# Kernel tuning notes

Hardware: AMD Instinct MI355X
Metric: run time of the kernel (lower is better)

Reference implementation:

```python
import jax, jax.numpy as jnp
from jax import lax
import numpy as np

D_MODEL = 1024
BATCH = 16
SEQ = 256
DEPTH = 2
DEC_BATCH = 2
DEC_SEQ = 2048
PAST_LEN = 256

GRID_W = 64
EPS = 1e-6
N_AB = (DEPTH + 1) // 2
N_C = DEPTH // 2
MLA_HEADS = 8
Q_RANK = 256
KV_RANK = 256
NOPE_DIM = 64
ROPE_DIM = 32
V_DIM = 64
ROPE_THETA = 10000.0
Q_BLOCK = 128
SSD_HEADS = 8
SSD_GROUPS = 2
SSD_HPG = SSD_HEADS // SSD_GROUPS
SSD_HEAD_DIM = 64
SSD_STATE = 128
D_SSD = SSD_HEADS * SSD_HEAD_DIM
CONV_W = 5
CONV_CH = D_SSD + 2 * SSD_GROUPS * SSD_STATE
CHUNK = 128
IN_SPLITS = (Q_RANK, KV_RANK, ROPE_DIM, D_SSD, CONV_CH, SSD_HEADS, SSD_HEADS)
IN_AB = sum(IN_SPLITS)
OUT_AB = MLA_HEADS * V_DIM + D_SSD
POOL_WINDOWS = (2, 4, 8, 16)
POOL_GC = D_MODEL // len(POOL_WINDOWS)
D_FF = ((8 * D_MODEL + 3 * 256 - 1) // (3 * 256)) * 256


def rmsnorm(x, g):
    xf = x.astype(jnp.float32)
    y = xf * lax.rsqrt(jnp.mean(xf * xf, axis=-1, keepdims=True) + EPS)
    return (y * g.astype(jnp.float32)).astype(x.dtype)


def split_last(x, sizes):
    idx = np.cumsum(np.array(sizes))[:-1].tolist()
    return jnp.split(x, idx, axis=-1)


def modulation(cvec, w_mod, b_mod):
    m = jnp.expand_dims(jax.nn.silu(cvec) @ w_mod + b_mod, -2)
    return split_last(m, (D_MODEL,) * 6)


def modulate(x, g, shift, scale):
    return rmsnorm(x, g) * (1 + scale) + shift


def axial_rope_tables(n_tokens):
    rows = n_tokens // GRID_W
    row = jnp.repeat(jnp.arange(rows, dtype=jnp.float32), GRID_W)
    col = jnp.tile(jnp.arange(GRID_W, dtype=jnp.float32), rows)
    half = ROPE_DIM // 2
    inv_freq = jnp.power(ROPE_THETA, -jnp.arange(0, half, 2, dtype=jnp.float32) / half)
    ang = jnp.concatenate([row[:, None] * inv_freq, col[:, None] * inv_freq], axis=-1)
    return jnp.cos(ang), jnp.sin(ang)


def apply_rope(x, cos, sin):
    xf = x.astype(jnp.float32)
    x1, x2 = xf[..., : ROPE_DIM // 2], xf[..., ROPE_DIM // 2:]
    return jnp.concatenate([x1 * cos - x2 * sin, x1 * sin + x2 * cos], axis=-1).astype(x.dtype)


def ab_project(h, w_in, q_norm, w_uq, kv_norm):
    b, L, _ = h.shape
    cq, ckv, k_pe, z, xbc, dt_f, dt_b = split_last(h @ w_in, IN_SPLITS)
    q = (rmsnorm(cq, q_norm) @ w_uq).reshape(b, L, MLA_HEADS, NOPE_DIM + ROPE_DIM)
    return q[..., :NOPE_DIM], q[..., NOPE_DIM:], rmsnorm(ckv, kv_norm), k_pe, z, xbc, dt_f, dt_b


def mla_expand_kv(ckv_n, w_ukv):
    b, L, _ = ckv_n.shape
    kv = (ckv_n @ w_ukv).reshape(b, L, MLA_HEADS, NOPE_DIM + V_DIM)
    return kv[..., :NOPE_DIM], kv[..., NOPE_DIM:]


def mla_attend(q_nope, q_pe, k_nope, k_pe, v):
    b, lq, h, _ = q_nope.shape
    nb = lq // Q_BLOCK
    scale = (NOPE_DIM + ROPE_DIM) ** -0.5

    def block(qs):
        qn, qp = qs
        s = jnp.einsum('bqhd,bkhd->bhqk', qn, k_nope) + jnp.einsum('bqhr,bkr->bhqk', qp, k_pe)
        p = jax.nn.softmax(s.astype(jnp.float32) * scale, axis=-1)
        return jnp.einsum('bhqk,bkhd->bqhd', p.astype(v.dtype), v)

    qn_b = q_nope.reshape(b, nb, Q_BLOCK, h, NOPE_DIM).transpose(1, 0, 2, 3, 4)
    qp_b = q_pe.reshape(b, nb, Q_BLOCK, h, ROPE_DIM).transpose(1, 0, 2, 3, 4)
    out = lax.map(block, (qn_b, qp_b))
    return out.transpose(1, 0, 2, 3, 4).reshape(b, lq, h * V_DIM)


def dwconv_centred(x, w, bias):
    y = lax.conv_general_dilated(x, w[:, None, :], window_strides=(1,),
                                 padding=[(CONV_W // 2, CONV_W // 2)],
                                 dimension_numbers=('NWC', 'WIO', 'NWC'),
                                 feature_group_count=x.shape[-1])
    return y + bias


def ssd_chunked(x, dt, A, Bm, Cm, h0):
    b, L, g, hg, p = x.shape
    n = Bm.shape[-1]
    nc = L // CHUNK
    f32 = jnp.float32
    dtf = dt.astype(f32)
    xdt = (x.astype(f32) * dtf[..., None]).reshape(b, nc, CHUNK, g, hg, p)
    a = (dtf * A.astype(f32)).reshape(b, nc, CHUNK, g, hg)
    Bc = Bm.astype(f32).reshape(b, nc, CHUNK, g, n)
    Cc = Cm.astype(f32).reshape(b, nc, CHUNK, g, n)
    acum = jnp.cumsum(a, axis=2)
    seg = acum[:, :, :, None] - acum[:, :, None, :]
    lower = jnp.tril(jnp.ones((CHUNK, CHUNK), dtype=bool))[:, :, None, None]
    decay = jnp.where(lower, jnp.exp(jnp.where(lower, seg, 0.0)), 0.0)
    cb = jnp.einsum('bcign,bcjgn->bcijg', Cc, Bc)
    y_diag = jnp.einsum('bcijg,bcijgh,bcjghp->bcighp', cb, decay, xdt)
    decay_end = jnp.exp(acum[:, :, -1:] - acum)
    chunk_states = jnp.einsum('bcjgn,bcjgh,bcjghp->bcghpn', Bc, decay_end, xdt)
    chunk_decay = jnp.exp(acum[:, :, -1])

    def step(h, inp):
        s, d = inp
        return d[..., None, None] * h + s, h

    h_final, h_prev = lax.scan(step, h0.astype(f32),
                               (jnp.moveaxis(chunk_states, 1, 0), jnp.moveaxis(chunk_decay, 1, 0)))
    h_prev = jnp.moveaxis(h_prev, 0, 1)
    y_off = jnp.einsum('bcign,bcghpn,bcigh->bcighp', Cc, h_prev, jnp.exp(acum))
    y = (y_diag + y_off).reshape(b, L, g, hg, p)
    return y.astype(x.dtype), h_final.astype(x.dtype)


def ssd_mixer(z, xbc, dt_f, dt_b, conv_w, conv_b, dt_bias_f, dt_bias_b, a_log_f, a_log_b,
              d_skip, norm_g, h0_f, h0_b):
    b, L, _ = z.shape
    xbc = jax.nn.silu(dwconv_centred(xbc, conv_w, conv_b))
    xs, Bm, Cm = split_last(xbc, (D_SSD, SSD_GROUPS * SSD_STATE, SSD_GROUPS * SSD_STATE))
    xs = xs.reshape(b, L, SSD_GROUPS, SSD_HPG, SSD_HEAD_DIM)
    Bm = Bm.reshape(b, L, SSD_GROUPS, SSD_STATE)
    Cm = Cm.reshape(b, L, SSD_GROUPS, SSD_STATE)

    def run_dir(dt_raw, dt_bias, a_log, h0, reverse):
        dt = jax.nn.softplus((dt_raw + dt_bias).astype(jnp.float32)).reshape(b, L, SSD_GROUPS, SSD_HPG)
        A = -jnp.exp(a_log.astype(jnp.float32)).reshape(SSD_GROUPS, SSD_HPG)
        xd, dd, Bd, Cd = xs, dt, Bm, Cm
        if reverse:
            xd, dd, Bd, Cd = jnp.flip(xd, 1), jnp.flip(dd, 1), jnp.flip(Bd, 1), jnp.flip(Cd, 1)
        y, hN = ssd_chunked(xd, dd, A, Bd, Cd,
                            h0.reshape(b, SSD_GROUPS, SSD_HPG, SSD_HEAD_DIM, SSD_STATE))
        if reverse:
            y = jnp.flip(y, 1)
        return y, hN.reshape(b, SSD_HEADS, SSD_HEAD_DIM, SSD_STATE)

    y_f, h_f = run_dir(dt_f, dt_bias_f, a_log_f, h0_f, False)
    y_b, h_b = run_dir(dt_b, dt_bias_b, a_log_b, h0_b, True)
    y = y_f + y_b + d_skip.reshape(SSD_GROUPS, SSD_HPG)[..., None] * xs
    y = y.reshape(b, L, D_SSD) * jax.nn.silu(z)
    y = rmsnorm(y.reshape(b, L, SSD_GROUPS, D_SSD // SSD_GROUPS),
                norm_g.reshape(SSD_GROUPS, D_SSD // SSD_GROUPS)).reshape(b, L, D_SSD)
    return y, h_f, h_b


def pool_mixer(h, w_pool, pool_scale):
    b, L, d = h.shape
    hf = h.astype(jnp.float32)
    cs = jnp.concatenate([jnp.zeros((b, 1, d), jnp.float32), jnp.cumsum(hf, axis=1)], axis=1)
    t = np.arange(L)
    outs = []
    for gi, w in enumerate(POOL_WINDOWS):
        lo = np.clip(t - w // 2, 0, L)
        hi = np.clip(t + w // 2, 0, L)
        cnt = jnp.asarray((hi - lo).astype(np.float32))[None, :, None]
        csg = cs[..., gi * POOL_GC:(gi + 1) * POOL_GC]
        mean = (jnp.take(csg, jnp.asarray(hi), axis=1) - jnp.take(csg, jnp.asarray(lo), axis=1)) / cnt
        outs.append(mean - hf[..., gi * POOL_GC:(gi + 1) * POOL_GC])
    pooled = jnp.stack(outs, axis=2).astype(h.dtype)
    out = jnp.einsum('blgc,gcd->blgd', pooled, w_pool).reshape(b, L, d)
    return out * pool_scale


def swiglu(h, w_gate, w_up, w_down):
    return (jax.nn.silu(h @ w_gate) * (h @ w_up)) @ w_down


def setup_inputs(seed: int = 0) -> dict:
    key = jax.random.key(seed)
    ks = jax.random.split(key, 40)
    nrm = jax.random.normal
    D = D_MODEL
    dt0 = jnp.exp(jax.random.uniform(ks[14], (N_AB, SSD_HEADS), minval=np.log(1e-3), maxval=np.log(1e-1)))
    dt1 = jnp.exp(jax.random.uniform(ks[15], (N_AB, SSD_HEADS), minval=np.log(1e-3), maxval=np.log(1e-1)))
    return {
        "x_prompt": nrm(ks[0], (BATCH, SEQ, D), jnp.float32),
        "x_sample": nrm(ks[1], (DEC_BATCH, DEC_SEQ, D), jnp.float32),
        "c": nrm(ks[2], (DEC_BATCH, D), jnp.float32),
        "cache_mla_ckv": nrm(ks[3], (DEC_BATCH, N_AB, PAST_LEN, KV_RANK), jnp.float32),
        "cache_mla_krope": nrm(ks[4], (DEC_BATCH, N_AB, PAST_LEN, ROPE_DIM), jnp.float32),
        "state_ssd_fwd": 0.1 * nrm(ks[5], (DEC_BATCH, N_AB, SSD_HEADS, SSD_HEAD_DIM, SSD_STATE), jnp.float32),
        "state_ssd_bwd": 0.1 * nrm(ks[6], (DEC_BATCH, N_AB, SSD_HEADS, SSD_HEAD_DIM, SSD_STATE), jnp.float32),
        "c_ctx": nrm(ks[7], (D,), jnp.float32),
        "w_mod": 0.5 * D ** -0.5 * nrm(ks[8], (DEPTH, D, 6 * D), jnp.float32),
        "b_mod": 0.01 * nrm(ks[9], (DEPTH, 6 * D), jnp.float32),
        "norm_pre_mix": 1.0 + 0.05 * nrm(ks[10], (DEPTH, D), jnp.float32),
        "norm_post_mix": 1.0 + 0.05 * nrm(ks[11], (DEPTH, D), jnp.float32),
        "norm_pre_ffn": 1.0 + 0.05 * nrm(ks[12], (DEPTH, D), jnp.float32),
        "norm_post_ffn": 1.0 + 0.05 * nrm(ks[13], (DEPTH, D), jnp.float32),
        "w_in_ab": D ** -0.5 * nrm(ks[16], (N_AB, D, IN_AB), jnp.float32),
        "q_norm": 1.0 + 0.05 * nrm(ks[17], (N_AB, Q_RANK), jnp.float32),
# ... rest of the reference not shown
```

## Files before the change

### kernel.hip

```cpp
#include <hip/hip_runtime.h>
#include <hip/hip_cooperative_groups.h>
#include <stdint.h>
#include <stdio.h>
namespace cg = cooperative_groups;

#ifndef SINGLE_LAUNCH
#define SINGLE_LAUNCH 1
#endif

typedef __attribute__((ext_vector_type(8))) short bf16x8;
typedef __attribute__((ext_vector_type(4))) float f32x4;
typedef unsigned short bf16_t;

#define DEVI __device__ __forceinline__

constexpr size_t OFF_WIN   = 0;
constexpr size_t OFF_WUQ   = OFF_WIN   + (size_t)2176*1024*2;
constexpr size_t OFF_WUKV  = OFF_WUQ   + (size_t)768*256*2;
constexpr size_t OFF_WOUT  = OFF_WUKV  + (size_t)1024*256*2;
constexpr size_t OFF_WPOOL = OFF_WOUT  + (size_t)1024*1024*2;
constexpr size_t OFF_WGU   = OFF_WPOOL + (size_t)4*256*256*2;
constexpr size_t OFF_WDN   = OFF_WGU   + (size_t)2*5632*1024*2;
constexpr size_t OFF_MOD   = OFF_WDN   + (size_t)2*1024*2816*2;
constexpr size_t OFF_R1    = OFF_MOD   + (size_t)2*3*6144*4;
// ... 3 lines not shown
constexpr size_t OFF_Q     = OFF_CAT   + (size_t)8192*1024*2;
constexpr size_t OFF_KN    = OFF_Q     + (size_t)8192*768*2;
constexpr size_t OFF_VT    = OFF_KN    + (size_t)8704*512*2;
constexpr size_t OFF_CQN   = OFF_VT    + (size_t)8704*512*2;
constexpr size_t OFF_CKV   = OFF_CQN   + (size_t)8192*256*2;
constexpr size_t OFF_KPE   = OFF_CKV   + (size_t)8704*256*2;
constexpr size_t OFF_XS    = OFF_KPE   + (size_t)8704*32*2;
constexpr size_t OFF_XST   = OFF_XS    + (size_t)8192*512*2;
constexpr size_t OFF_BM    = OFF_XST   + (size_t)8192*512*2;
constexpr size_t OFF_BT    = OFF_BM    + (size_t)8192*256*2;
constexpr size_t OFF_CM    = OFF_BT    + (size_t)8192*256*2;
constexpr size_t OFF_DTV   = OFF_CM    + (size_t)8192*256*2;
constexpr size_t OFF_CUM   = OFF_DTV   + (size_t)2*8192*8*4;
constexpr size_t OFF_TOT   = OFF_CUM   + (size_t)2*8192*8*4;
constexpr size_t OFF_BAR   = OFF_TOT   + 4096;
constexpr size_t OFF_END   = OFF_BAR   + 16384;

constexpr size_t OUT_CKV = 8388608, OUT_KR = 9437184, OUT_SF = 9568256, OUT_SB = 10616832;

struct P {
  const float *x_prompt, *x_sample, *c, *cache_ckv, *cache_kr, *st_f, *st_b, *c_ctx;
  const float *w_mod, *b_mod, *n_pre_mix, *n_post_mix, *n_pre_ffn, *n_post_ffn;
  const float *w_in, *q_norm, *w_uq, *kv_norm, *w_ukv, *conv_w, *conv_b, *dtb_f, *dtb_b, *alog_f, *alog_b;
  const float *ssd_d, *ssd_norm, *w_out, *pool_w, *pool_scale, *w_gate, *w_up, *w_down;
  float* out;
  char* ws;
};

#define WSB(off) ((bf16_t*)(p.ws + (off)))
#define WSF(off) ((float*)(p.ws + (off)))

// ... 11 lines not shown
}
DEVI float silu(float x) { return x / (1.f + __expf(-x)); }
DEVI float wave_sum(float v) {
#pragma unroll
  for (int o = 32; o > 0; o >>= 1) v += __shfl_xor(v, o, 64);
  return v;
}
DEVI f32x4 mfma16(bf16x8 a, bf16x8 b, f32x4 c) { return __builtin_amdgcn_mfma_f32_16x16x32_bf16(a, b, c, 0, 0, 0); }

DEVI float rope_freq(int m) { return exp2f(-(float)m * 1.6609640474436813f); }
DEVI void fast_sincos(float ang, float& sn, float& cs) {
  float rev = ang * 0.15915494309189535f;
  rev -= rintf(rev);
  sn = __builtin_amdgcn_sinf(rev);
  cs = __builtin_amdgcn_cosf(rev);
}
DEVI int opaque_tid() { int t = threadIdx.x; asm volatile("" : "+v"(t)); return t; }
DEVI int swz_tile(int t, int T) {
  int q = T >> 3, r = T & 7, x = t & 7, off = t >> 3;
  return (x < r ? x * (q + 1) : r * (q + 1) + (x - r) * q) + off;
}

__shared__ __attribute__((aligned(16))) char g_smem[73728];
#define NOINL __device__ __forceinline__

constexpr int LDT = 72;
constexpr int TILE_E = 128 * LDT;

template <class Epi>
DEVI void gemm_tile(const bf16_t* __restrict__ A, int lda, const bf16_t* __restrict__ B, int ldb, int K,
// ... 246 lines not shown
    const int nn = id >> 3, kc = id & 7;
    const int n = n0 + nn;
    uint4 pk;
    pk.x = pack2(tile[(kc * 8 + 0) * 65 + nn], tile[(kc * 8 + 1) * 65 + nn]);
    pk.y = pack2(tile[(kc * 8 + 2) * 65 + nn], tile[(kc * 8 + 3) * 65 + nn]);
    pk.z = pack2(tile[(kc * 8 + 4) * 65 + nn], tile[(kc * 8 + 5) * 65 + nn]);
    pk.w = pack2(tile[(kc * 8 + 6) * 65 + nn], tile[(kc * 8 + 7) * 65 + nn]);
    int drow = n;
    if (mode == 1) drow = (n >> 4) * 32 + (n & 15);
    else if (mode == 2) drow = (n >> 4) * 32 + 16 + (n & 15);
    *(uint4*)(dst + (size_t)drow * K + k0 + kc * 8) = pk;
  }
  __syncthreads();
}

template <bool UPD, bool MOD, bool FIRST>
DEVI void rowop(const P& p, const float* msrc, const float* wpost, int gate_idx, const float* wpre, int shift_idx,
                int scale_idx, int layer_g, int layer_m) {
  const int lane = threadIdx.x & 63, wave = threadIdx.x >> 6;
  const float* modg = WSF(OFF_MOD) + (size_t)layer_g * 3 * 6144;
  const float* modm = WSF(OFF_MOD) + (size_t)layer_m * 3 * 6144;
  bf16_t* hbuf = WSB(OFF_H);
  for (int r = blockIdx.x * 4 + wave; r < 8192; r += gridDim.x * 4) {
    const int v = r < 4096 ? 0 : 1 + ((r - 4096) >> 11);
    const float* mvg = modg + v * 6144;
    const float* mvm = modm + v * 6144;
    const float* xin = FIRST ? (r < 4096 ? p.x_prompt + (size_t)r * 1024 : p.x_sample + (size_t)(r - 4096) * 1024)
                             : p.out + (size_t)r * 1024;
    float4 x[4];
#pragma unroll
    for (int i = 0; i < 4; ++i) x[i] = *(const float4*)(xin + lane * 4 + 256 * i);
    if (UPD) {
      float4 m[4];
      float ss = 0.f;
#pragma unroll
      for (int i = 0; i < 4; ++i) {
        m[i] = *(const float4*)(msrc + (size_t)r * 1024 + lane * 4 + 256 * i);
        ss += m[i].x * m[i].x + m[i].y * m[i].y + m[i].z * m[i].z + m[i].w * m[i].w;
      }
      ss = wave_sum(ss);
      const float rs = rsqrtf(ss * (1.f / 1024.f) + 1e-6f);
#pragma unroll
      for (int i = 0; i < 4; ++i) {
        const int col = lane * 4 + 256 * i;
        const float4 wp = *(const float4*)(wpost + col);
        const float4 g = *(const float4*)(mvg + gate_idx * 1024 + col);
        x[i].x += g.x * (m[i].x * rs * wp.x);
        x[i].y += g.y * (m[i].y * rs * wp.y);
        x[i].z += g.z * (m[i].z * rs * wp.z);
        x[i].w += g.w * (m[i].w * rs * wp.w);
        *(float4*)(p.out + (size_t)r * 1024 + col) = x[i];
      }
    }
    if (MOD) {
      float ss = 0.f;
#pragma unroll
      for (int i = 0; i < 4; ++i) ss += x[i].x * x[i].x + x[i].y * x[i].y + x[i].z * x[i].z + x[i].w * x[i].w;
      ss = wave_sum(ss);
      const float rs = rsqrtf(ss * (1.f / 1024.f) + 1e-6f);
#pragma unroll
      for (int i = 0; i < 4; ++i) {
        const int col = lane * 4 + 256 * i;
        const float4 wp = *(const float4*)(wpre + col);
        const float4 sh = *(const float4*)(mvm + shift_idx * 1024 + col);
        const float4 sc = *(const float4*)(mvm + scale_idx * 1024 + col);
        uint2 o;
// ... 334 lines not shown
    f32x4 sacc[4];
#pragma unroll
    for (int n = 0; n < 4; ++n) sacc[n] = (f32x4){0.f, 0.f, 0.f, 0.f};
#pragma unroll
    for (int ks = 0; ks < 3; ++ks)
#pragma unroll
      for (int n = 0; n < 4; ++n) {
        const bf16x8 a = *(const bf16x8*)(sK + (n * 16 + lr) * LDK + ks * 32 + lg * 8);
        sacc[n] = mfma16(a, qf[ks], sacc[n]);
      }
    float mx = sacc[0][0];
#pragma unroll
    for (int n = 0; n < 4; ++n)
#pragma unroll
      for (int q = 0; q < 4; ++q) mx = fmaxf(mx, sacc[n][q]);
    mx = fmaxf(mx, __shfl_xor(mx, 16, 64));
    mx = fmaxf(mx, __shfl_xor(mx, 32, 64));
    const float mnew = fmaxf(mrun, mx);
    const float alpha = __builtin_amdgcn_exp2f(mrun - mnew);
    mrun = mnew;
    float ps = 0.f;
#pragma unroll
    for (int n = 0; n < 4; ++n)
#pragma unroll
      for (int q = 0; q < 4; ++q) { const float e = __builtin_amdgcn_exp2f(sacc[n][q] - mnew); sacc[n][q] = e; ps += e; }
    lrun = lrun * alpha + ps;
#pragma unroll
    for (int i = 0; i < 4; ++i)
#pragma unroll
      for (int q = 0; q < 4; ++q) oacc[i][q] *= alpha;
#pragma unroll
    for (int ks = 0; ks < 2; ++ks) {
// ... 3 lines not shown
      pf.u[2] = pack2(sacc[2 * ks + 1][0], sacc[2 * ks + 1][1]);
      pf.u[3] = pack2(sacc[2 * ks + 1][2], sacc[2 * ks + 1][3]);
#pragma unroll
      for (int m = 0; m < 4; ++m) {
        union { bf16x8 v; uint2 h[2]; } av;
        const bf16_t* vp = sV + (m * 16 + lr) * LDV + ks * 32 + lg * 4;
        av.h[0] = *(const uint2*)(vp);
        av.h[1] = *(const uint2*)(vp + 16);
        oacc[m] = mfma16(av.v, pf.v, oacc[m]);
      }
    }
    __builtin_amdgcn_sched_barrier(0);
    AT_WRITE((kt + 1) & 1)
    __syncthreads();
  }
  lrun += __shfl_xor(lrun, 16, 64);
  lrun += __shfl_xor(lrun, 32, 64);
  const float inv = 1.f / lrun;
#pragma unroll
  for (int m = 0; m < 4; ++m) {
    uint2 o;
    o.x = pack2(oacc[m][0] * inv, oacc[m][1] * inv);
    o.y = pack2(oacc[m][2] * inv, oacc[m][3] * inv);
    *(uint2*)(WSB(OFF_CAT) + (size_t)qrow * 1024 + hh * 64 + m * 16 + lg * 4) = o;
  }
}

NOINL void ssd_y_item(const P& p, int item) {
  char* smem = g_smem;
  const int tid = opaque_tid(), lane = tid & 63, wave = tid >> 6, lr = lane & 15, lg = lane >> 4;
  const int cidx = item >> 2, half = (item >> 1) & 1, g = item & 1;
  const int r0 = cidx * 128;
  const int hh = g * 4 + wave;
  constexpr int LDC = 136, LDM = 72;
  bf16_t* sC = (bf16_t*)smem;
  bf16_t* sB = sC + 64 * LDC;
  bf16_t* sM = sB + 64 * LDC + wave * 64 * LDM;
  float* rowss = (float*)((bf16_t*)smem + 2 * 64 * LDC + 4 * 64 * LDM);
  const float* cum = WSF(OFF_CUM);
  const float* dtv = WSF(OFF_DTV);
  const int srow = tid >> 4, scol = (tid & 15) * 8;
  uint4 pb0, pb1, pb2, pb3;
  {
    const bf16_t* cs = WSB(OFF_CM) + (size_t)(r0 + half * 64 + srow) * 256 + g * 128 + scol;
    const bf16_t* bs = WSB(OFF_BM) + (size_t)(r0 + srow) * 256 + g * 128 + scol;
    const uint4 c0 = *(const uint4*)(cs), c1 = *(const uint4*)(cs + 16 * 256), c2 = *(const uint4*)(cs + 32 * 256), c3 = *(const uint4*)(cs + 48 * 256);
    const uint4 b0 = *(const uint4*)(bs), b1 = *(const uint4*)(bs + 16 * 256), b2 = *(const uint4*)(bs + 32 * 256), b3 = *(const uint4*)(bs + 48 * 256);
    pb0 = *(const uint4*)(bs + 64 * 256); pb1 = *(const uint4*)(bs + 80 * 256); pb2 = *(const uint4*)(bs + 96 * 256); pb3 = *(const uint4*)(bs + 112 * 256);
    bf16_t* wc = sC + srow * LDC + scol;
    bf16_t* wb = sB + srow * LDC + scol;
    *(uint4*)(wc) = c0; *(uint4*)(wc + 16 * LDC) = c1; *(uint4*)(wc + 32 * LDC) = c2; *(uint4*)(wc + 48 * LDC) = c3;
    *(uint4*)(wb) = b0; *(uint4*)(wb + 16 * LDC) = b1; *(uint4*)(wb + 32 * LDC) = b2; *(uint4*)(wb + 48 * LDC) = b3;
  }
  __syncthreads();
  f32x4 Y[4][4];
#pragma unroll
  for (int i = 0; i < 4; ++i)
#pragma unroll
    for (int j = 0; j < 4; ++j) Y[i][j] = (f32x4){0.f, 0.f, 0.f, 0.f};
#pragma unroll 1
  for (int jh = 0; jh < 2; ++jh) {
    if (jh == 1) {
      __syncthreads();
      bf16_t* wb = sB + srow * LDC + scol;
      *(uint4*)(wb) = pb0; *(uint4*)(wb + 16 * LDC) = pb1; *(uint4*)(wb + 32 * LDC) = pb2; *(uint4*)(wb + 48 * LDC) = pb3;
      __syncthreads();
    }
#pragma unroll 1
    for (int dir = 0; dir < 2; ++dir) {
      const bool use = dir == 0 ? (jh <= half) : (jh >= half);
      if (!use) continue;
      bf16x8 xf[2][4];
#pragma unroll
      for (int ks = 0; ks < 2; ++ks)
#pragma unroll
        for (int pt = 0; pt < 4; ++pt)
          xf[ks][pt] = *(const bf16x8*)(WSB(OFF_XST) + (size_t)(hh * 64 + pt * 16 + lr) * 8192 + r0 + jh * 64 + ks * 32 + lg * 8);
      float ci[4], cj[4][4], dj[4][4];
#pragma unroll
      for (int it = 0; it < 4; ++it) ci[it] = cum[((size_t)dir * 8192 + r0 + half * 64 + it * 16 + lr) * 8 + hh];
#pragma unroll
      for (int jt = 0; jt < 4; ++jt)
#pragma unroll
        for (int q = 0; q < 4; ++q) {
          const size_t tj = (size_t)dir * 8192 + r0 + jh * 64 + jt * 16 + lg * 4 + q;
          cj[jt][q] = cum[tj * 8 + hh];
          dj[jt][q] = dtv[tj * 8 + hh];
        }
#pragma unroll
      for (int it = 0; it < 4; ++it) {
        f32x4 cb[4];
#pragma unroll
        for (int jt = 0; jt < 4; ++jt) cb[jt] = (f32x4){0.f, 0.f, 0.f, 0.f};
#pragma unroll
        for (int ks = 0; ks < 4; ++ks) {
          const bf16x8 b = *(const bf16x8*)(sC + (it * 16 + lr) * LDC + ks * 32 + lg * 8);
#pragma unroll
          for (int jt = 0; jt < 4; ++jt) {
            const bf16x8 a = *(const bf16x8*)(sB + (jt * 16 + lr) * LDC + ks * 32 + lg * 8);
            cb[jt] = mfma16(a, b, cb[jt]);
          }
        }
        const int ti = half * 64 + it * 16 + lr;
#pragma unroll
        for (int jt = 0; jt < 4; ++jt) {
          float v[4];
#pragma unroll
          for (int q = 0; q < 4; ++q) {
            const int tj = jh * 64 + jt * 16 + lg * 4 + q;
            const bool ok = dir == 0 ? (tj <= ti) : (tj >= ti);
            v[q] = ok ? cb[jt][q] * __expf(ci[it] - cj[jt][q]) * dj[jt][q] : 0.f;
          }
          uint2 o;
          o.x = pack2(v[0], v[1]);
          o.y = pack2(v[2], v[3]);
          *(uint2*)(sM + (it * 16 + lr) * LDM + jt * 16 + lg * 4) = o;
        }
        __builtin_amdgcn_sched_barrier(0);
      }
      asm volatile("s_waitcnt lgkmcnt(0)" ::: "memory");
#pragma unroll
      for (int ks = 0; ks < 2; ++ks) {
        bf16x8 af[4];
#pragma unroll
        for (int it = 0; it < 4; ++it) af[it] = *(const bf16x8*)(sM + (it * 16 + lr) * LDM + ks * 32 + lg * 8);
#pragma unroll
        for (int it = 0; it < 4; ++it)
#pragma unroll
          for (int pt = 0; pt < 4; ++pt) Y[it][pt] = mfma16(af[it], xf[ks][pt], Y[it][pt]);
      }
      asm volatile("s_waitcnt lgkmcnt(0)" ::: "memory");
      __builtin_amdgcn_sched_barrier(0);
    }
  }
#pragma unroll 1
  for (int dir = 0; dir < 2; ++dir) {
    const bf16_t* hp = WSB(OFF_H) + ((size_t)(dir * 64 + cidx) * 8 + hh) * 8192;
    float ei[4][4];
#pragma unroll
    for (int it = 0; it < 4; ++it)
#pragma unroll
      for (int q = 0; q < 4; ++q)
        ei[it][q] = __expf(cum[((size_t)dir * 8192 + r0 + half * 64 + it * 16 + lg * 4 + q) * 8 + hh]);
#pragma unroll
    for (int pt = 0; pt < 4; ++pt) {
      bf16x8 bfr[4];
#pragma unroll
      for (int ks = 0; ks < 4; ++ks) bfr[ks] = *(const bf16x8*)(hp + (size_t)(pt * 16 + lr) * 128 + ks * 32 + lg * 8);
      f32x4 T[4];
#pragma unroll
      for (int it = 0; it < 4; ++it) T[it] = (f32x4){0.f, 0.f, 0.f, 0.f};
#pragma unroll
      for (int ks = 0; ks < 4; ++ks)
#pragma unroll
        for (int it = 0; it < 4; ++it) {
          const bf16x8 a = *(const bf16x8*)(sC + (it * 16 + lr) * LDC + ks * 32 + lg * 8);
          T[it] = mfma16(a, bfr[ks], T[it]);
        }
#pragma unroll
      for (int it = 0; it < 4; ++it)
#pragma unroll
        for (int q = 0; q < 4; ++q) Y[it][pt][q] += ei[it][q] * T[it][q];
    }
    __builtin_amdgcn_sched_barrier(0);
  }
  const float dsk = p.ssd_d[hh];
  const float* proj = WSF(OFF_R1);
#pragma unroll
  for (int i = 0; i < 4; ++i) {
#pragma unroll
    for (int q = 0; q < 4; ++q) {
      const int il = i * 16 + lg * 4 + q;
      const size_t r = (size_t)r0 + half * 64 + il;
      float ss = 0.f;
#pragma unroll
      for (int j = 0; j < 4; ++j) {
        const int ch = hh * 64 + j * 16 + lr;
        const float xs = bf2f(WSB(OFF_XS)[r * 512 + ch]);
        const float z = proj[r * 2096 + 544 + ch];
        const float y = (Y[i][j][q] + dsk * xs) * silu(z);
        Y[i][j][q] = y;
        ss += y * y;
      }
      ss += __shfl_xor(ss, 1, 64);
      ss += __shfl_xor(ss, 2, 64);
      ss += __shfl_xor(ss, 4, 64);
      ss += __shfl_xor(ss, 8, 64);
      if (lr == 0) rowss[wave * 64 + il] = ss;
    }
    __builtin_amdgcn_sched_barrier(0);
  }
  __syncthreads();
#pragma unroll
  for (int i = 0; i < 4; ++i) {
#pragma unroll
    for (int q = 0; q < 4; ++q) {
      const int il = i * 16 + lg * 4 + q;
      const size_t r = (size_t)r0 + half * 64 + il;
      const float tot = rowss[il] + rowss[64 + il] + rowss[128 + il] + rowss[192 + il];
      const float rs = rsqrtf(tot * (1.f / 256.f) + 1e-6f);
#pragma unroll
      for (int j = 0; j < 4; ++j) {
        const int ch = hh * 64 + j * 16 + lr;
        WSB(OFF_CAT)[r * 1024 + 512 + ch] = f2bf(Y[i][j][q] * rs * p.ssd_norm[ch]);
      }
    }
    __builtin_amdgcn_sched_barrier(0);
  }
  __syncthreads();
}

template <int W2>
DEVI void pool_item(const bf16_t* __restrict__ h, bf16_t* __restrict__ dst, int r, int cc) {
// ... 50 lines not shown
      TileInfo r;
      int m, n; tile_mn(t, 64, 17, m, n);
      r.m0 = m * 128; r.n0 = n * 128; r.ctx = 0;
      r.a = A + (size_t)r.m0 * 1024; r.b = B + (size_t)r.n0 * 1024;
      return r;
    },
    [&](int ctx, int row, int col, f32x4 v0, f32x4 v1) {
#pragma unroll
      for (int q = 0; q < 4; ++q) {
        if (col < 2096) proj[(size_t)(row + q) * 2096 + col] = v0[q];
        if (col + 16 < 2096) proj[(size_t)(row + q) * 2096 + col + 16] = v1[q];
      }
    });
}

NOINL void ph_gemm_f32out(const P& p, const bf16_t* A, int lda, const bf16_t* B, int ldb, int K, float* C, int N) {
  const int nN = N / 128;
  gemm_stream(64 * nN, lda, ldb, K, g_smem,
    [=](int t) {
      TileInfo r;
      int m, n; tile_mn(t, 64, nN, m, n);
      r.m0 = m * 128; r.n0 = n * 128; r.ctx = 0;
      r.a = A + (size_t)r.m0 * lda; r.b = B + (size_t)r.n0 * ldb;
      return r;
    },
    [&](int ctx, int row, int col, f32x4 v0, f32x4 v1) {
#pragma unroll
      for (int q = 0; q < 4; ++q) {
        C[(size_t)(row + q) * N + col] = v0[q];
        C[(size_t)(row + q) * N + col + 16] = v1[q];
      }
    });
}

NOINL void ph_gemm_q(const P& p) {
  bf16_t* qo = WSB(OFF_Q);
  const bf16_t* A = WSB(OFF_CQN);
  const bf16_t* B = WSB(OFF_WUQ);
  gemm_stream(64 * 6, 256, 256, 256, g_smem,
    [=](int t) {
      TileInfo r;
      int m, n; tile_mn(t, 64, 6, m, n);
      r.m0 = m * 128; r.n0 = n * 128; r.ctx = 0;
      r.a = A + (size_t)r.m0 * 256; r.b = B + (size_t)r.n0 * 256;
      return r;
// ... 62 lines not shown
    [=](int t) {
      TileInfo r;
      int m, n; tile_mn(t, 64, 44, m, n);
      r.m0 = m * 128; r.n0 = n * 128; r.ctx = 0;
      r.a = A + (size_t)r.m0 * 1024; r.b = B + (size_t)r.n0 * 1024;
      return r;
    },
    [&](int ctx, int row, int col, f32x4 v0, f32x4 v1) {
      const int oc = (col >> 5) * 16 + (col & 15);
#pragma unroll
      for (int q = 0; q < 4; ++q) gu[(size_t)(row + q) * 2816 + oc] = f2bf(silu(v0[q]) * v1[q]);
    });
}

NOINL void ph_gemm_pool(const P& p) {
  float* mix = WSF(OFF_R1);
  const bf16_t* A = WSB(OFF_CAT);
  const bf16_t* B = WSB(OFF_WPOOL);
  gemm_stream(512, 1024, 256, 256, g_smem,
    [=](int t) {
      TileInfo r;
      const int id = swz_tile(t, 512);
      const int g = id >> 7, rem = id & 127;
      r.m0 = (rem >> 1) * 128; r.n0 = (rem & 1) * 128; r.ctx = g;
      r.a = A + (size_t)r.m0 * 1024 + g * 256; r.b = B + (size_t)g * 65536 + (size_t)r.n0 * 256;
      return r;
    },
    [&](int g, int row, int col, f32x4 v0, f32x4 v1) {
      const int c0 = g * 256 + col;
      const float s0 = p.pool_scale[c0], s1 = p.pool_scale[c0 + 16];
#pragma unroll
      for (int q = 0; q < 4; ++q) {
        mix[(size_t)(row + q) * 1024 + c0] = v0[q] * s0;
        mix[(size_t)(row + q) * 1024 + c0 + 16] = v1[q] * s1;
      }
    });
}


#define XB_TMO      128
#define XB_XCNT(j)  (256  + 64 * (j))
#define XB_XSUB(j)  (1280 + 64 * (j))
#define XB_XGEN(j)  (2304 + 64 * (j))
#define XB_TOP      3328
#define XB_TOPGEN   3392
#define XCD_BAR_WORDS 3456
#define XB_SPIN_CAP (1u << 22)
#define LAS __attribute__((address_space(3)))
DEVI unsigned xb_ld(unsigned* p) { return __hip_atomic_load(p, __ATOMIC_RELAXED, __HIP_MEMORY_SCOPE_AGENT); }
// ... 77 lines not shown
#endif
        for (int t = blockIdx.x; t < 384 + 5200; t += gridDim.x) {
          if (t < 384) gemv_tile(p, t); else transpose_tile(p, t - 384);
        }
    }
  }
  if (lo <= 0 && 0 + 1 < hi) xcd_barrier(xb);
  PH(1) if (lo <= 1 && 1 < hi) {
#if (REPMASK >> 1) & 1
    int nrep = 2; asm volatile("" : "+s"(nrep));
    for (int rep = 0; rep < nrep; ++rep) {
      if (rep) xcd_barrier(xb);
#else
    {
#endif
        rowop<false, true, true>(p, nullptr, nullptr, 0, p.n_pre_mix, 0, 1, 0, 0);
    }
  }
  if (lo <= 1 && 1 + 1 < hi) xcd_barrier(xb);
  PH(2) if (lo <= 2 && 2 < hi) {
#if (REPMASK >> 2) & 1
    int nrep = 2; asm volatile("" : "+s"(nrep));
    for (int rep = 0; rep < nrep; ++rep) {
      if (rep) xcd_barrier(xb);
#else
    {
#endif
        ph_gemm_proj(p);
    }
  }
  if (lo <= 2 && 2 + 1 < hi) xcd_barrier(xb);
// ... 34 lines not shown
    {
#endif
        scan_states(p);
    }
  }
  if (lo <= 5 && 5 + 1 < hi) xcd_barrier(xb);
  PH(6) if (lo <= 6 && 6 < hi) {
#if (REPMASK >> 6) & 1
    int nrep = 2; asm volatile("" : "+s"(nrep));
    for (int rep = 0; rep < nrep; ++rep) {
      if (rep) xcd_barrier(xb);
#else
    {
#endif
        for (int t = blockIdx.x; t < 1024; t += gridDim.x) {
#if (REPMASK >> 6) & 1
          if (rep && ((P6PROBE == 1) == (t >= 512 && t < 768))) continue;
#endif
          if (t >= 512 && t < 768) ssd_y_item(p, t - 512);
          else {
            const int first = t < 512 ? t : 512 + (t - 768);
            const int cnt = t < 512 ? 1 : 2;
            for (int k = 0; k < cnt; ++k) attn_item(p, first + k * 256);
          }
        }
    }
  }
  if (lo <= 6 && 6 + 1 < hi) xcd_barrier(xb);
  PH(7) if (lo <= 7 && 7 < hi) {
#if (REPMASK >> 7) & 1
    int nrep = 2; asm volatile("" : "+s"(nrep));
    for (int rep = 0; rep < nrep; ++rep) {
      if (rep) xcd_barrier(xb);
#else
    {
#endif
        ph_gemm_f32out(p, WSB(OFF_CAT), 1024, WSB(OFF_WOUT), 1024, 1024, WSF(OFF_R1), 1024);
    }
  }
  if (lo <= 7 && 7 + 1 < hi) xcd_barrier(xb);
  PH(8) if (lo <= 8 && 8 < hi) {
#if (REPMASK >> 8) & 1
    int nrep = 2; asm volatile("" : "+s"(nrep));
    for (int rep = 0; rep < nrep; ++rep) {
      if (rep) xcd_barrier(xb);
#else
    {
#endif
        rowop<true, true, true>(p, WSF(OFF_R1), p.n_post_mix, 2, p.n_pre_ffn, 3, 4, 0, 0);
    }
  }
  if (lo <= 8 && 8 + 1 < hi) xcd_barrier(xb);
  PH(9) if (lo <= 9 && 9 < hi) {
#if (REPMASK >> 9) & 1
    int nrep = 2; asm volatile("" : "+s"(nrep));
    for (int rep = 0; rep < nrep; ++rep) {
      if (rep) xcd_barrier(xb);
#else
    {
#endif
        ph_gemm_ffn_up(p, 0);
    }
  }
  if (lo <= 9 && 9 + 1 < hi) xcd_barrier(xb);
  PH(10) if (lo <= 10 && 10 < hi) {
#if (REPMASK >> 10) & 1
    int nrep = 2; asm volatile("" : "+s"(nrep));
    for (int rep = 0; rep < nrep; ++rep) {
      if (rep) xcd_barrier(xb);
#else
    {
#endif
        ph_gemm_f32out(p, WSB(OFF_R1), 2816, WSB(OFF_WDN), 2816, 2816, WSF(OFF_R2), 1024);
    }
  }
  if (lo <= 10 && 10 + 1 < hi) xcd_barrier(xb);
  PH(11) if (lo <= 11 && 11 < hi) {
#if (REPMASK >> 11) & 1
    int nrep = 2; asm volatile("" : "+s"(nrep));
    for (int rep = 0; rep < nrep; ++rep) {
      if (rep) xcd_barrier(xb);
#else
    {
#endif
        rowop<true, true, false>(p, WSF(OFF_R2), p.n_post_ffn, 5, p.n_pre_mix + 1024, 0, 1, 0, 1);
    }
  }
  if (lo <= 11 && 11 + 1 < hi) xcd_barrier(xb);
  PH(12) if (lo <= 12 && 12 < hi) {
#if (REPMASK >> 12) & 1
    int nrep = 2; asm volatile("" : "+s"(nrep));
    for (int rep = 0; rep < nrep; ++rep) {
      if (rep) xcd_barrier(xb);
#else
    {
#endif
        pool_phase(p);
    }
  }
  if (lo <= 12 && 12 + 1 < hi) xcd_barrier(xb);
// ... 5 lines not shown
#else
    {
#endif
        ph_gemm_pool(p);
    }
  }
  if (lo <= 13 && 13 + 1 < hi) xcd_barrier(xb);
  PH(14) if (lo <= 14 && 14 < hi) {
#if (REPMASK >> 14) & 1
    int nrep = 2; asm volatile("" : "+s"(nrep));
    for (int rep = 0; rep < nrep; ++rep) {
      if (rep) xcd_barrier(xb);
#else
    {
#endif
        rowop<true, true, false>(p, WSF(OFF_R1), p.n_post_mix + 1024, 2, p.n_pre_ffn + 1024, 3, 4, 1, 1);
    }
  }
  if (lo <= 14 && 14 + 1 < hi) xcd_barrier(xb);
  PH(15) if (lo <= 15 && 15 < hi) {
#if (REPMASK >> 15) & 1
    int nrep = 2; asm volatile("" : "+s"(nrep));
    for (int rep = 0; rep < nrep; ++rep) {
      if (rep) xcd_barrier(xb);
#else
    {
#endif
        ph_gemm_ffn_up(p, 1);
    }
  }
  if (lo <= 15 && 15 + 1 < hi) xcd_barrier(xb);
  PH(16) if (lo <= 16 && 16 < hi) {
#if (REPMASK >> 16) & 1
    int nrep = 2; asm volatile("" : "+s"(nrep));
    for (int rep = 0; rep < nrep; ++rep) {
      if (rep) xcd_barrier(xb);
#else
    {
#endif
        ph_gemm_f32out(p, WSB(OFF_R1), 2816, WSB(OFF_WDN) + (size_t)1024 * 2816, 2816, 2816, WSF(OFF_R2), 1024);
    }
  }
  if (lo <= 16 && 16 + 1 < hi) xcd_barrier(xb);
  PH(17) if (lo <= 17 && 17 < hi) {
#if (REPMASK >> 17) & 1
    int nrep = 2; asm volatile("" : "+s"(nrep));
    for (int rep = 0; rep < nrep; ++rep) {
      if (rep) xcd_barrier(xb);
#else
    {
#endif
        rowop<true, false, false>(p, WSF(OFF_R2), p.n_post_ffn + 1024, 5, nullptr, 0, 0, 1, 1);
    }
  }
}

extern "C" void kernel_launch(void* const* d_in, const int* in_sizes, int n_in, void* d_out, int out_size, void* d_ws,
                              size_t ws_size, hipStream_t stream) {
  P p{};
  const float** f = (const float**)&p;
  for (int i = 0; i < 33; ++i) f[i] = (const float*)d_in[i];
  p.out = (float*)d_out;
  p.ws = (char*)d_ws;
  static int grid_blocks = 0;
  if (!grid_blocks) {
    int dev = 0, cus = 0, per_cu = 0;
    hipGetDevice(&dev);
// ... 17 lines not shown
```

Baseline: 939.0 us.

## Store intermediates in bf16, split SSD y items finer, use permlane reductions

GEMM outputs feeding the row ops (out-proj, pool, FFN down) and the running residual between layers are now stored as bf16 in the workspace rather than fp32, with fp32 written only in the final row op. This roughly halves memory traffic in those phases. The SSD output phase now splits each chunk into four 32-row quarters instead of two 64-row halves, and the attention/SSD work assignment is rebalanced. Softmax cross-lane max and sum reductions use permlane swap builtins instead of shuffles. The cost is lower precision in the residual stream and activations.

```diff
diff --git a/kernel.hip b/kernel.hip
--- a/kernel.hip
+++ b/kernel.hip
@@ -41,7 +41,9 @@
 constexpr size_t OFF_CUM   = OFF_DTV   + (size_t)2*8192*8*4;
 constexpr size_t OFF_TOT   = OFF_CUM   + (size_t)2*8192*8*4;
 constexpr size_t OFF_BAR   = OFF_TOT   + 4096;
-constexpr size_t OFF_END   = OFF_BAR   + 16384;
+constexpr size_t OFF_XR    = OFF_BAR   + 16384;
+constexpr size_t OFF_END   = OFF_XR    + (size_t)8192*1024*2;
+static_assert(OFF_END <= ((size_t)256 << 20), "workspace map exceeds 256 MiB");
 
 constexpr size_t OUT_CKV = 8388608, OUT_KR = 9437184, OUT_SF = 9568256, OUT_SB = 10616832;
 
@@ -83,6 +85,19 @@
   rev -= rintf(rev);
   sn = __builtin_amdgcn_sinf(rev);
   cs = __builtin_amdgcn_cosf(rev);
+}
+typedef unsigned hwu32x2 __attribute__((ext_vector_type(2)));
+DEVI float quad_max(float x) {
+  hwu32x2 r = __builtin_amdgcn_permlane16_swap(__float_as_uint(x), __float_as_uint(x), false, false);
+  x = fmaxf(__uint_as_float(r[0]), __uint_as_float(r[1]));
+  r = __builtin_amdgcn_permlane32_swap(__float_as_uint(x), __float_as_uint(x), false, false);
+  return fmaxf(__uint_as_float(r[0]), __uint_as_float(r[1]));
+}
+DEVI float quad_sum(float x) {
+  hwu32x2 r = __builtin_amdgcn_permlane16_swap(__float_as_uint(x), __float_as_uint(x), false, false);
+  x = __uint_as_float(r[0]) + __uint_as_float(r[1]);
+  r = __builtin_amdgcn_permlane32_swap(__float_as_uint(x), __float_as_uint(x), false, false);
+  return __uint_as_float(r[0]) + __uint_as_float(r[1]);
 }
 DEVI int opaque_tid() { int t = threadIdx.x; asm volatile("" : "+v"(t)); return t; }
 DEVI int swz_tile(int t, int T) {
@@ -359,8 +374,8 @@
   __syncthreads();
 }
 
-template <bool UPD, bool MOD, bool FIRST>
-DEVI void rowop(const P& p, const float* msrc, const float* wpost, int gate_idx, const float* wpre, int shift_idx,
+template <bool UPD, bool MOD, bool FIRST, bool LASTW>
+DEVI void rowop(const P& p, const bf16_t* msrc, const float* wpost, int gate_idx, const float* wpre, int shift_idx,
                 int scale_idx, int layer_g, int layer_m) {
   const int lane = threadIdx.x & 63, wave = threadIdx.x >> 6;
   const float* modg = WSF(OFF_MOD) + (size_t)layer_g * 3 * 6144;
@@ -370,17 +385,27 @@
     const int v = r < 4096 ? 0 : 1 + ((r - 4096) >> 11);
     const float* mvg = modg + v * 6144;
     const float* mvm = modm + v * 6144;
-    const float* xin = FIRST ? (r < 4096 ? p.x_prompt + (size_t)r * 1024 : p.x_sample + (size_t)(r - 4096) * 1024)
-                             : p.out + (size_t)r * 1024;
     float4 x[4];
-#pragma unroll
-    for (int i = 0; i < 4; ++i) x[i] = *(const float4*)(xin + lane * 4 + 256 * i);
+    if (FIRST) {
+      const float* xin = r < 4096 ? p.x_prompt + (size_t)r * 1024 : p.x_sample + (size_t)(r - 4096) * 1024;
+#pragma unroll
+      for (int i = 0; i < 4; ++i) x[i] = *(const float4*)(xin + lane * 4 + 256 * i);
+    } else {
+#pragma unroll
+      for (int i = 0; i < 4; ++i) {
+        const uint2 xb = *(const uint2*)(WSB(OFF_XR) + (size_t)r * 1024 + lane * 4 + 256 * i);
+        x[i].x = __uint_as_float(xb.x << 16); x[i].y = __uint_as_float(xb.x & 0xffff0000u);
+        x[i].z = __uint_as_float(xb.y << 16); x[i].w = __uint_as_float(xb.y & 0xffff0000u);
+      }
+    }
     if (UPD) {
       float4 m[4];
       float ss = 0.f;
 #pragma unroll
       for (int i = 0; i < 4; ++i) {
-        m[i] = *(const float4*)(msrc + (size_t)r * 1024 + lane * 4 + 256 * i);
+        const uint2 mb = *(const uint2*)(msrc + (size_t)r * 1024 + lane * 4 + 256 * i);
+        m[i].x = __uint_as_float(mb.x << 16); m[i].y = __uint_as_float(mb.x & 0xffff0000u);
+        m[i].z = __uint_as_float(mb.y << 16); m[i].w = __uint_as_float(mb.y & 0xffff0000u);
         ss += m[i].x * m[i].x + m[i].y * m[i].y + m[i].z * m[i].z + m[i].w * m[i].w;
       }
       ss = wave_sum(ss);
@@ -394,7 +419,13 @@
         x[i].y += g.y * (m[i].y * rs * wp.y);
         x[i].z += g.z * (m[i].z * rs * wp.z);
         x[i].w += g.w * (m[i].w * rs * wp.w);
-        *(float4*)(p.out + (size_t)r * 1024 + col) = x[i];
+        if (LASTW) *(float4*)(p.out + (size_t)r * 1024 + col) = x[i];
+        else {
+          uint2 xo;
+          xo.x = pack2(x[i].x, x[i].y);
+          xo.y = pack2(x[i].z, x[i].w);
+          *(uint2*)(WSB(OFF_XR) + (size_t)r * 1024 + col) = xo;
+        }
       }
     }
     if (MOD) {
@@ -759,8 +790,7 @@
     for (int n = 0; n < 4; ++n)
 #pragma unroll
       for (int q = 0; q < 4; ++q) mx = fmaxf(mx, sacc[n][q]);
-    mx = fmaxf(mx, __shfl_xor(mx, 16, 64));
-    mx = fmaxf(mx, __shfl_xor(mx, 32, 64));
+    mx = quad_max(mx);
     const float mnew = fmaxf(mrun, mx);
     const float alpha = __builtin_amdgcn_exp2f(mrun - mnew);
     mrun = mnew;
@@ -794,8 +824,7 @@
     AT_WRITE((kt + 1) & 1)
     __syncthreads();
   }
-  lrun += __shfl_xor(lrun, 16, 64);
-  lrun += __shfl_xor(lrun, 32, 64);
+  lrun = quad_sum(lrun);
   const float inv = 1.f / lrun;
 #pragma unroll
   for (int m = 0; m < 4; ++m) {
@@ -809,7 +838,7 @@
 NOINL void ssd_y_item(const P& p, int item) {
   char* smem = g_smem;
   const int tid = opaque_tid(), lane = tid & 63, wave = tid >> 6, lr = lane & 15, lg = lane >> 4;
-  const int cidx = item >> 2, half = (item >> 1) & 1, g = item & 1;
+  const int cidx = item >> 3, qt = (item >> 1) & 3, half = qt >> 1, g = item & 1;
   const int r0 = cidx * 128;
   const int hh = g * 4 + wave;
   constexpr int LDC = 136, LDM = 72;
@@ -822,20 +851,20 @@
   const int srow = tid >> 4, scol = (tid & 15) * 8;
   uint4 pb0, pb1, pb2, pb3;
   {
-    const bf16_t* cs = WSB(OFF_CM) + (size_t)(r0 + half * 64 + srow) * 256 + g * 128 + scol;
+    const bf16_t* cs = WSB(OFF_CM) + (size_t)(r0 + qt * 32 + srow) * 256 + g * 128 + scol;
     const bf16_t* bs = WSB(OFF_BM) + (size_t)(r0 + srow) * 256 + g * 128 + scol;
-    const uint4 c0 = *(const uint4*)(cs), c1 = *(const uint4*)(cs + 16 * 256), c2 = *(const uint4*)(cs + 32 * 256), c3 = *(const uint4*)(cs + 48 * 256);
+    const uint4 c0 = *(const uint4*)(cs), c1 = *(const uint4*)(cs + 16 * 256);
     const uint4 b0 = *(const uint4*)(bs), b1 = *(const uint4*)(bs + 16 * 256), b2 = *(const uint4*)(bs + 32 * 256), b3 = *(const uint4*)(bs + 48 * 256);
     pb0 = *(const uint4*)(bs + 64 * 256); pb1 = *(const uint4*)(bs + 80 * 256); pb2 = *(const uint4*)(bs + 96 * 256); pb3 = *(const uint4*)(bs + 112 * 256);
     bf16_t* wc = sC + srow * LDC + scol;
     bf16_t* wb = sB + srow * LDC + scol;
-    *(uint4*)(wc) = c0; *(uint4*)(wc + 16 * LDC) = c1; *(uint4*)(wc + 32 * LDC) = c2; *(uint4*)(wc + 48 * LDC) = c3;
+    *(uint4*)(wc) = c0; *(uint4*)(wc + 16 * LDC) = c1;
     *(uint4*)(wb) = b0; *(uint4*)(wb + 16 * LDC) = b1; *(uint4*)(wb + 32 * LDC) = b2; *(uint4*)(wb + 48 * LDC) = b3;
   }
   __syncthreads();
-  f32x4 Y[4][4];
-#pragma unroll
-  for (int i = 0; i < 4; ++i)
+  f32x4 Y[2][4];
+#pragma unroll
+  for (int i = 0; i < 2; ++i)
 #pragma unroll
     for (int j = 0; j < 4; ++j) Y[i][j] = (f32x4){0.f, 0.f, 0.f, 0.f};
 #pragma unroll 1
@@ -856,9 +885,9 @@
 #pragma unroll
         for (int pt = 0; pt < 4; ++pt)
           xf[ks][pt] = *(const bf16x8*)(WSB(OFF_XST) + (size_t)(hh * 64 + pt * 16 + lr) * 8192 + r0 + jh * 64 + ks * 32 + lg * 8);
-      float ci[4], cj[4][4], dj[4][4];
-#pragma unroll
-      for (int it = 0; it < 4; ++it) ci[it] = cum[((size_t)dir * 8192 + r0 + half * 64 + it * 16 + lr) * 8 + hh];
+      float ci[2], cj[4][4], dj[4][4];
+#pragma unroll
+      for (int it = 0; it < 2; ++it) ci[it] = cum[((size_t)dir * 8192 + r0 + qt * 32 + it * 16 + lr) * 8 + hh];
 #pragma unroll
       for (int jt = 0; jt < 4; ++jt)
 #pragma unroll
@@ -868,7 +897,7 @@
           dj[jt][q] = dtv[tj * 8 + hh];
         }
 #pragma unroll
-      for (int it = 0; it < 4; ++it) {
+      for (int it = 0; it < 2; ++it) {
         f32x4 cb[4];
 #pragma unroll
         for (int jt = 0; jt < 4; ++jt) cb[jt] = (f32x4){0.f, 0.f, 0.f, 0.f};
@@ -881,7 +910,7 @@
             cb[jt] = mfma16(a, b, cb[jt]);
           }
         }
-        const int ti = half * 64 + it * 16 + lr;
+        const int ti = qt * 32 + it * 16 + lr;
 #pragma unroll
         for (int jt = 0; jt < 4; ++jt) {
           float v[4];
@@ -901,11 +930,11 @@
       asm volatile("s_waitcnt lgkmcnt(0)" ::: "memory");
 #pragma unroll
       for (int ks = 0; ks < 2; ++ks) {
-        bf16x8 af[4];
-#pragma unroll
-        for (int it = 0; it < 4; ++it) af[it] = *(const bf16x8*)(sM + (it * 16 + lr) * LDM + ks * 32 + lg * 8);
-#pragma unroll
-        for (int it = 0; it < 4; ++it)
+        bf16x8 af[2];
+#pragma unroll
+        for (int it = 0; it < 2; ++it) af[it] = *(const bf16x8*)(sM + (it * 16 + lr) * LDM + ks * 32 + lg * 8);
+#pragma unroll
+        for (int it = 0; it < 2; ++it)
 #pragma unroll
           for (int pt = 0; pt < 4; ++pt) Y[it][pt] = mfma16(af[it], xf[ks][pt], Y[it][pt]);
       }
@@ -916,29 +945,29 @@
 #pragma unroll 1
   for (int dir = 0; dir < 2; ++dir) {
     const bf16_t* hp = WSB(OFF_H) + ((size_t)(dir * 64 + cidx) * 8 + hh) * 8192;
-    float ei[4][4];
-#pragma unroll
-    for (int it = 0; it < 4; ++it)
+    float ei[2][4];
+#pragma unroll
+    for (int it = 0; it < 2; ++it)
 #pragma unroll
       for (int q = 0; q < 4; ++q)
-        ei[it][q] = __expf(cum[((size_t)dir * 8192 + r0 + half * 64 + it * 16 + lg * 4 + q) * 8 + hh]);
+        ei[it][q] = __expf(cum[((size_t)dir * 8192 + r0 + qt * 32 + it * 16 + lg * 4 + q) * 8 + hh]);
 #pragma unroll
     for (int pt = 0; pt < 4; ++pt) {
       bf16x8 bfr[4];
 #pragma unroll
       for (int ks = 0; ks < 4; ++ks) bfr[ks] = *(const bf16x8*)(hp + (size_t)(pt * 16 + lr) * 128 + ks * 32 + lg * 8);
-      f32x4 T[4];
-#pragma unroll
-      for (int it = 0; it < 4; ++it) T[it] = (f32x4){0.f, 0.f, 0.f, 0.f};
+      f32x4 T[2];
+#pragma unroll
+      for (int it = 0; it < 2; ++it) T[it] = (f32x4){0.f, 0.f, 0.f, 0.f};
 #pragma unroll
       for (int ks = 0; ks < 4; ++ks)
 #pragma unroll
-        for (int it = 0; it < 4; ++it) {
+        for (int it = 0; it < 2; ++it) {
           const bf16x8 a = *(const bf16x8*)(sC + (it * 16 + lr) * LDC + ks * 32 + lg * 8);
           T[it] = mfma16(a, bfr[ks], T[it]);
         }
 #pragma unroll
-      for (int it = 0; it < 4; ++it)
+      for (int it = 0; it < 2; ++it)
 #pragma unroll
         for (int q = 0; q < 4; ++q) Y[it][pt][q] += ei[it][q] * T[it][q];
     }
@@ -947,11 +976,11 @@
   const float dsk = p.ssd_d[hh];
   const float* proj = WSF(OFF_R1);
 #pragma unroll
-  for (int i = 0; i < 4; ++i) {
+  for (int i = 0; i < 2; ++i) {
 #pragma unroll
     for (int q = 0; q < 4; ++q) {
       const int il = i * 16 + lg * 4 + q;
-      const size_t r = (size_t)r0 + half * 64 + il;
+      const size_t r = (size_t)r0 + qt * 32 + il;
       float ss = 0.f;
 #pragma unroll
       for (int j = 0; j < 4; ++j) {
@@ -972,11 +1001,11 @@
   }
   __syncthreads();
 #pragma unroll
-  for (int i = 0; i < 4; ++i) {
+  for (int i = 0; i < 2; ++i) {
 #pragma unroll
     for (int q = 0; q < 4; ++q) {
       const int il = i * 16 + lg * 4 + q;
-      const size_t r = (size_t)r0 + half * 64 + il;
+      const size_t r = (size_t)r0 + qt * 32 + il;
       const float tot = rowss[il] + rowss[64 + il] + rowss[128 + il] + rowss[192 + il];
       const float rs = rsqrtf(tot * (1.f / 256.f) + 1e-6f);
 #pragma unroll
@@ -1057,7 +1086,7 @@
     });
 }
 
-NOINL void ph_gemm_f32out(const P& p, const bf16_t* A, int lda, const bf16_t* B, int ldb, int K, float* C, int N) {
+NOINL void ph_gemm_f32out(const P& p, const bf16_t* A, int lda, const bf16_t* B, int ldb, int K, bf16_t* C, int N) {
   const int nN = N / 128;
   gemm_stream(64 * nN, lda, ldb, K, g_smem,
     [=](int t) {
@@ -1070,8 +1099,8 @@
     [&](int ctx, int row, int col, f32x4 v0, f32x4 v1) {
 #pragma unroll
       for (int q = 0; q < 4; ++q) {
-        C[(size_t)(row + q) * N + col] = v0[q];
-        C[(size_t)(row + q) * N + col + 16] = v1[q];
+        C[(size_t)(row + q) * N + col] = f2bf(v0[q]);
+        C[(size_t)(row + q) * N + col + 16] = f2bf(v1[q]);
       }
     });
 }
@@ -1164,7 +1193,7 @@
 }
 
 NOINL void ph_gemm_pool(const P& p) {
-  float* mix = WSF(OFF_R1);
+  bf16_t* mix = WSB(OFF_R1);
   const bf16_t* A = WSB(OFF_CAT);
   const bf16_t* B = WSB(OFF_WPOOL);
   gemm_stream(512, 1024, 256, 256, g_smem,
@@ -1181,8 +1210,8 @@
       const float s0 = p.pool_scale[c0], s1 = p.pool_scale[c0 + 16];
 #pragma unroll
       for (int q = 0; q < 4; ++q) {
-        mix[(size_t)(row + q) * 1024 + c0] = v0[q] * s0;
-        mix[(size_t)(row + q) * 1024 + c0 + 16] = v1[q] * s1;
+        mix[(size_t)(row + q) * 1024 + c0] = f2bf(v0[q] * s0);
+        mix[(size_t)(row + q) * 1024 + c0 + 16] = f2bf(v1[q] * s1);
       }
     });
 }
@@ -1290,7 +1319,7 @@
 #else
     {
 #endif
-        rowop<false, true, true>(p, nullptr, nullptr, 0, p.n_pre_mix, 0, 1, 0, 0);
+        rowop<false, true, true, false>(p, nullptr, nullptr, 0, p.n_pre_mix, 0, 1, 0, 0);
     }
   }
   if (lo <= 1 && 1 + 1 < hi) xcd_barrier(xb);
@@ -1355,15 +1384,8 @@
     {
 #endif
         for (int t = blockIdx.x; t < 1024; t += gridDim.x) {
-#if (REPMASK >> 6) & 1
-          if (rep && ((P6PROBE == 1) == (t >= 512 && t < 768))) continue;
-#endif
-          if (t >= 512 && t < 768) ssd_y_item(p, t - 512);
-          else {
-            const int first = t < 512 ? t : 512 + (t - 768);
-            const int cnt = t < 512 ? 1 : 2;
-            for (int k = 0; k < cnt; ++k) attn_item(p, first + k * 256);
-          }
+          if (t >= 512) ssd_y_item(p, t - 512);
+          attn_item(p, t);
         }
     }
   }
@@ -1376,7 +1398,7 @@
 #else
     {
 #endif
-        ph_gemm_f32out(p, WSB(OFF_CAT), 1024, WSB(OFF_WOUT), 1024, 1024, WSF(OFF_R1), 1024);
+        ph_gemm_f32out(p, WSB(OFF_CAT), 1024, WSB(OFF_WOUT), 1024, 1024, WSB(OFF_R1), 1024);
     }
   }
   if (lo <= 7 && 7 + 1 < hi) xcd_barrier(xb);
@@ -1388,7 +1410,7 @@
 #else
     {
 #endif
-        rowop<true, true, true>(p, WSF(OFF_R1), p.n_post_mix, 2, p.n_pre_ffn, 3, 4, 0, 0);
+        rowop<true, true, true, false>(p, WSB(OFF_R1), p.n_post_mix, 2, p.n_pre_ffn, 3, 4, 0, 0);
     }
   }
   if (lo <= 8 && 8 + 1 < hi) xcd_barrier(xb);
@@ -1412,7 +1434,7 @@
 #else
     {
 #endif
-        ph_gemm_f32out(p, WSB(OFF_R1), 2816, WSB(OFF_WDN), 2816, 2816, WSF(OFF_R2), 1024);
+        ph_gemm_f32out(p, WSB(OFF_R1), 2816, WSB(OFF_WDN), 2816, 2816, WSB(OFF_R2), 1024);
     }
   }
   if (lo <= 10 && 10 + 1 < hi) xcd_barrier(xb);
@@ -1424,7 +1446,7 @@
 #else
     {
 #endif
-        rowop<true, true, false>(p, WSF(OFF_R2), p.n_post_ffn, 5, p.n_pre_mix + 1024, 0, 1, 0, 1);
+        rowop<true, true, false, false>(p, WSB(OFF_R2), p.n_post_ffn, 5, p.n_pre_mix + 1024, 0, 1, 0, 1);
     }
   }
   if (lo <= 11 && 11 + 1 < hi) xcd_barrier(xb);
@@ -1460,7 +1482,7 @@
 #else
     {
 #endif
-        rowop<true, true, false>(p, WSF(OFF_R1), p.n_post_mix + 1024, 2, p.n_pre_ffn + 1024, 3, 4, 1, 1);
+        rowop<true, true, false, false>(p, WSB(OFF_R1), p.n_post_mix + 1024, 2, p.n_pre_ffn + 1024, 3, 4, 1, 1);
     }
   }
   if (lo <= 14 && 14 + 1 < hi) xcd_barrier(xb);
@@ -1484,7 +1506,7 @@
 #else
     {
 #endif
-        ph_gemm_f32out(p, WSB(OFF_R1), 2816, WSB(OFF_WDN) + (size_t)1024 * 2816, 2816, 2816, WSF(OFF_R2), 1024);
+        ph_gemm_f32out(p, WSB(OFF_R1), 2816, WSB(OFF_WDN) + (size_t)1024 * 2816, 2816, 2816, WSB(OFF_R2), 1024);
     }
   }
   if (lo <= 16 && 16 + 1 < hi) xcd_barrier(xb);
@@ -1496,7 +1518,7 @@
 #else
     {
 #endif
-        rowop<true, false, false>(p, WSF(OFF_R2), p.n_post_ffn + 1024, 5, nullptr, 0, 0, 1, 1);
+        rowop<true, false, false, true>(p, WSB(OFF_R2), p.n_post_ffn + 1024, 5, nullptr, 0, 0, 1, 1);
     }
   }
 }
```

Result: no change. 921.2 us (-1.9%).
